# Performance work log

Measured on AMD Instinct MI355X. Metric: run time of the kernel, lower is better.

The kernel has to match this reference:

```python
import math
import jax, jax.numpy as jnp
from jax import lax

D_MODEL = 1024
BATCH = 8
SEQ = 2048
DEPTH = 4
DEC_BATCH = 128
DEC_SEQ = 8
PAST_LEN = 16384

SSD_HEAD_DIM = 64
SSD_HEADS = D_MODEL // SSD_HEAD_DIM
SSD_INNER = SSD_HEADS * SSD_HEAD_DIM
SSD_GROUPS = 2
SSD_STATE = 128
SSD_CONV = 4
SSD_CHUNK = 128
SSD_CONV_DIM = SSD_INNER + 2 * SSD_GROUPS * SSD_STATE
DT_MIN = 0.001
DT_MAX = 0.1
SGU_WIDTH = D_MODEL // 2
SGU_GROUPS = 4
SGU_CHUNK = 128
SGU_GW = SGU_WIDTH // SGU_GROUPS
POOL_WIDTH = D_MODEL // 2
POOL_WINDOWS = (2, 4, 8, 16)
POOL_GROUPS = len(POOL_WINDOWS)
POOL_GW = POOL_WIDTH // POOL_GROUPS
POOL_BUF = max(POOL_WINDOWS) - 1
D_FF = -(-8 * D_MODEL // (3 * 256)) * 256
PLE_DIM = 256
N_BRANCH = 3
EPS = 1e-6
O_Z = 0
O_XBC = O_Z + SSD_INNER
O_DT = O_XBC + SSD_CONV_DIM
O_UV = O_DT + SSD_HEADS
O_POOL = O_UV + 2 * SGU_WIDTH
O_GATE = O_POOL + POOL_WIDTH
IN_DIM = O_GATE + N_BRANCH * D_MODEL


def rmsnorm(x, g):
    xf = x.astype(jnp.float32)
    y = xf * lax.rsqrt(jnp.mean(xf * xf, axis=-1, keepdims=True) + EPS)
    return (y * g.astype(jnp.float32)).astype(x.dtype)


def segsum(a):
    cs = jnp.cumsum(a, axis=-1)
    diff = cs[..., :, None] - cs[..., None, :]
    T = a.shape[-1]
    mask = jnp.tril(jnp.ones((T, T), dtype=bool))
    return jnp.where(mask, diff, -jnp.inf)


def ssd_scan(xdt, da, b, c, h0):
    n, L, H, P = xdt.shape
    G, N = b.shape[2], b.shape[3]
    R = H // G
    Q = min(SSD_CHUNK, L)
    Lp = -(-L // Q) * Q
    pad = Lp - L
    if pad:
        pw = ((0, 0), (0, pad), (0, 0), (0, 0))
        xdt = jnp.pad(xdt, pw)
        b = jnp.pad(b, pw)
        c = jnp.pad(c, pw)
        da = jnp.pad(da, ((0, 0), (0, pad), (0, 0)))
    nc = Lp // Q
    X = xdt.reshape(n, nc, Q, G, R, P)
    A = da.reshape(n, nc, Q, G, R).transpose(0, 3, 4, 1, 2)
    Bc = b.reshape(n, nc, Q, G, N)
    Cc = c.reshape(n, nc, Q, G, N)
    A_cs = jnp.cumsum(A, axis=-1)
    Lmat = jnp.exp(segsum(A))
    CB = jnp.einsum('bclgn,bcsgn->bgcls', Cc, Bc)
    y_diag = jnp.einsum('bgrcls,bcsgrp->bclgrp', CB[:, :, None] * Lmat, X)
    decay_states = jnp.exp(A_cs[..., -1:] - A_cs)
    states = jnp.einsum('bclgn,bgrcl,bclgrp->bcgrpn', Bc, decay_states, X)
    states = jnp.concatenate([h0.reshape(n, 1, G, R, P, N), states], axis=1)
    chunk_tot = jnp.pad(A_cs[..., -1], ((0, 0), (0, 0), (0, 0), (1, 0)))
    decay_chunk = jnp.exp(segsum(chunk_tot))
    new_states = jnp.einsum('bgrzc,bcgrpn->bzgrpn', decay_chunk, states)
    prev_states, final = new_states[:, :-1], new_states[:, -1]
    y_off = jnp.einsum('bclgn,bcgrpn,bgrcl->bclgrp', Cc, prev_states, jnp.exp(A_cs))
    y = (y_diag + y_off).reshape(n, Lp, H, P)[:, :L]
    return y, final.reshape(n, H, P, N)


def ssd_branch(z, xbc, dt_raw, conv_buf, h0, conv_w, conv_b, dt_bias, a_log, d_skip, norm_g):
    n, L, _ = xbc.shape
    dtype = xbc.dtype
    f32 = jnp.float32
    xp = jnp.concatenate([conv_buf.astype(dtype), xbc], axis=1)
    new_conv = xp[:, -(SSD_CONV - 1):]
    acc = xp[:, 0:L] * conv_w[0]
    for k in range(1, SSD_CONV):
        acc = acc + xp[:, k:k + L] * conv_w[k]
    xbc_c = jax.nn.silu((acc + conv_b).astype(f32))
    xs = xbc_c[..., :SSD_INNER].reshape(n, L, SSD_HEADS, SSD_HEAD_DIM)
    bs = xbc_c[..., SSD_INNER:SSD_INNER + SSD_GROUPS * SSD_STATE].reshape(n, L, SSD_GROUPS, SSD_STATE)
    cs = xbc_c[..., SSD_INNER + SSD_GROUPS * SSD_STATE:].reshape(n, L, SSD_GROUPS, SSD_STATE)
    dt = jax.nn.softplus(dt_raw.astype(f32) + dt_bias.astype(f32))
    a = -jnp.exp(a_log.astype(f32))
    y, h_last = ssd_scan(xs * dt[..., None], dt * a, bs, cs, h0.astype(f32))
    y = y + d_skip.astype(f32)[:, None] * xs
    y = y.reshape(n, L, SSD_INNER) * jax.nn.silu(z.astype(f32))
    yg = y.reshape(n, L, SSD_GROUPS, SSD_INNER // SSD_GROUPS)
    yg = yg * lax.rsqrt(jnp.mean(yg * yg, axis=-1, keepdims=True) + EPS)
    y = yg.reshape(n, L, SSD_INNER) * norm_g.astype(f32)
    return y.astype(dtype), new_conv, h_last.astype(h0.dtype)


def sgu_branch(uv, ln_g, ln_b, w_sp, b_sp):
    n, L, _ = uv.shape
    dtype = uv.dtype
    f32 = jnp.float32
    a = jax.nn.gelu(uv.astype(f32))
    u, v = a[..., :SGU_WIDTH], a[..., SGU_WIDTH:]
    mu = jnp.mean(v, axis=-1, keepdims=True)
    var = jnp.mean(jnp.square(v - mu), axis=-1, keepdims=True)
    vn = (v - mu) * lax.rsqrt(var + EPS) * ln_g.astype(f32) + ln_b.astype(f32)
    Lp = -(-L // SGU_CHUNK) * SGU_CHUNK
    vp = jnp.pad(vn, ((0, 0), (0, Lp - L), (0, 0)))
    vc = vp.reshape(n, Lp // SGU_CHUNK, SGU_CHUNK, SGU_GROUPS, SGU_GW)
    wm = w_sp.astype(f32) * jnp.tril(jnp.ones((SGU_CHUNK, SGU_CHUNK), f32))
    s = jnp.einsum('gts,bcsgd->bctgd', wm, vc) + b_sp.astype(f32).T[None, None, :, :, None]
    s = s.reshape(n, Lp, SGU_WIDTH)[:, :L]
    return (u * s).astype(dtype), vn.astype(dtype)


def pool_branch(xc, buf, start, pool_w, pool_scale):
    n, L, C = xc.shape
    f32 = jnp.float32
    xf = xc.astype(f32)
    xp = jnp.concatenate([buf.astype(f32), xf], axis=1)
    new_buf = xp[:, -POOL_BUF:].astype(xc.dtype)
    cs = jnp.concatenate([jnp.zeros((n, 1, C), f32), jnp.cumsum(xp, axis=1)], axis=1)
    pos = start + jnp.arange(L)
    means = []
    for g, w in enumerate(POOL_WINDOWS):
        sl = slice(g * POOL_GW, (g + 1) * POOL_GW)
        hi = cs[:, POOL_BUF + 1:POOL_BUF + 1 + L, sl]
        lo = cs[:, POOL_BUF + 1 - w:POOL_BUF + 1 - w + L, sl]
        cnt = jnp.minimum(pos + 1, w).astype(f32)
        means.append((hi - lo) / cnt[None, :, None])
    pooled = jnp.concatenate(means, axis=-1)
    d = (pooled - xf).reshape(n, L, POOL_GROUPS, POOL_GW)
    y = jnp.einsum('blgc,gcd->blgd', d, pool_w.astype(f32)).reshape(n, L, C) * pool_scale.astype(f32)
    return y.astype(xc.dtype), new_buf


def trunk(x, p, conv_state, ssm_state, pool_state, start, W):
    (norm_mix, w_in, conv_w, conv_b, dt_bias, a_log, d_skip, ssd_norm, sgu_ln_g, sgu_ln_b,
     w_spatial, b_spatial, pool_w, pool_scale, w_br_a, w_br_b, w_br_c, w_out, norm_ffn,
     w_gate_up, w_down, norm_ple, w_ple_gate, w_ple_up, final_norm) = W
    n, L, _ = x.shape
    v_from = ((start + L - 1) // SGU_CHUNK) * SGU_CHUNK - start
    convs, ssms, pools, vrows = [], [], [], []
    for i in range(DEPTH):
        h = rmsnorm(x, norm_mix[i])
        proj = h @ w_in[i]
        ya, c_new, s_new = ssd_branch(proj[..., O_Z:O_XBC], proj[..., O_XBC:O_DT], proj[..., O_DT:O_UV],
                                      conv_state[i], ssm_state[i], conv_w[i], conv_b[i], dt_bias[i],
                                      a_log[i], d_skip[i], ssd_norm[i])
        yb, v_new = sgu_branch(proj[..., O_UV:O_POOL], sgu_ln_g[i], sgu_ln_b[i], w_spatial[i], b_spatial[i])
        yc, p_new = pool_branch(proj[..., O_POOL:O_GATE], pool_state[i], start, pool_w[i], pool_scale[i])
        g = jax.nn.sigmoid(proj[..., O_GATE:].astype(jnp.float32)).astype(x.dtype)
        merged = (g[..., :D_MODEL] * (ya @ w_br_a[i])
                  + g[..., D_MODEL:2 * D_MODEL] * (yb @ w_br_b[i])
                  + g[..., 2 * D_MODEL:] * (yc @ w_br_c[i]))
        x = x + merged @ w_out[i]
        h = rmsnorm(x, norm_ffn[i])
        gu = h @ w_gate_up[i]
        x = x + (jax.nn.silu(gu[..., :D_FF]) * gu[..., D_FF:]) @ w_down[i]
        h = rmsnorm(x, norm_ple[i])
        x = x + (p[i] @ w_ple_up[i]) * jax.nn.sigmoid(h @ w_ple_gate[i])
        convs.append(c_new)
        ssms.append(s_new)
        pools.append(p_new)
        vrows.append(v_new[:, v_from:])
    y = rmsnorm(x, final_norm)
    return y, jnp.stack(convs), jnp.stack(ssms), jnp.stack(pools), jnp.stack(vrows)


def setup_inputs(seed: int = 0) -> dict:
    key = jax.random.key(seed)
    keys = list(jax.random.split(key, 32))
    f32 = jnp.float32

    def nrm(k, shape, scale):
        return jax.random.normal(k, shape, f32) * scale

    x_prompt = nrm(keys[0], (BATCH, SEQ, D_MODEL), 1.0)
    x_sample = nrm(keys[1], (DEC_BATCH, DEC_SEQ, D_MODEL), 1.0)
    state_conv = nrm(keys[2], (DEPTH, DEC_BATCH, SSD_CONV - 1, SSD_CONV_DIM), 1.0)
    state_ssm = nrm(keys[3], (DEPTH, DEC_BATCH, SSD_HEADS, SSD_HEAD_DIM, SSD_STATE), 0.3)
    state_pool = nrm(keys[4], (DEPTH, DEC_BATCH, POOL_BUF, POOL_WIDTH), 1.0)
    p_prompt = nrm(keys[5], (DEPTH, BATCH, SEQ, PLE_DIM), 1.0)
    p_sample = nrm(keys[6], (DEPTH, DEC_BATCH, DEC_SEQ, PLE_DIM), 1.0)
    norm_mix = 1.0 + nrm(keys[7], (DEPTH, D_MODEL), 0.02)
    w_in = nrm(keys[8], (DEPTH, D_MODEL, IN_DIM), D_MODEL ** -0.5)
    conv_w = nrm(keys[9], (DEPTH, SSD_CONV, SSD_CONV_DIM), SSD_CONV ** -0.5)
    conv_b = nrm(keys[10], (DEPTH, SSD_CONV_DIM), 0.02)
    dt0 = jnp.exp(jax.random.uniform(keys[11], (DEPTH, SSD_HEADS), f32, math.log(DT_MIN), math.log(DT_MAX)))
    dt_bias = dt0 + jnp.log(-jnp.expm1(-dt0))
    a_log = jnp.log(jax.random.uniform(keys[12], (DEPTH, SSD_HEADS), f32, 1.0, 16.0))
    d_skip = 1.0 + nrm(keys[13], (DEPTH, SSD_HEADS), 0.02)
    ssd_norm = 1.0 + nrm(keys[14], (DEPTH, SSD_INNER), 0.02)
    sgu_ln_g = 1.0 + nrm(keys[15], (DEPTH, SGU_WIDTH), 0.02)
    sgu_ln_b = nrm(keys[16], (DEPTH, SGU_WIDTH), 0.02)
    w_spatial = nrm(keys[17], (DEPTH, SGU_GROUPS, SGU_CHUNK, SGU_CHUNK), SGU_CHUNK ** -0.5)
# ... rest of the reference not shown
```

## Files before the change

kernel.hip:

```cpp
#include <hip/hip_runtime.h>
#include <hip/hip_cooperative_groups.h>
#include <cstdio>
namespace cg = cooperative_groups;

#define LAS __attribute__((address_space(3)))
typedef unsigned short bf16_t;
typedef unsigned char uchar;
typedef short bf16x8 __attribute__((ext_vector_type(8)));
typedef float f32x4 __attribute__((ext_vector_type(4)));
typedef unsigned u32x4 __attribute__((ext_vector_type(4)));
typedef unsigned u32x2 __attribute__((ext_vector_type(2)));

#ifndef MULTI_LAUNCH
#define MULTI_LAUNCH 0
#endif

constexpr int MT = 17408, MPR = 16384, DM = 1024, NPROJ = 7168, NIN = 7424, DFF = 2816;
constexpr float EPS = 1e-6f;
constexpr int NTHR = 512;
constexpr int LDS_BYTES = 143360;
constexpr int C_Z = 0, C_XBC = 1024, C_U = 2560, C_V = 3072, C_POOL = 3584, C_GA = 4096, C_GB = 5120, C_GC = 6144;
constexpr size_t al256(size_t x) { return (x + 255) & ~(size_t)255; }
constexpr size_t WS_WIN = 0;
constexpr size_t WS_WBR = WS_WIN + (size_t)4 * NIN * 1024 * 2;
constexpr size_t WS_WOUT = WS_WBR + (size_t)4 * 1024 * 2048 * 2;
constexpr size_t WS_WGU = WS_WOUT + (size_t)4 * 1024 * 1024 * 2;
constexpr size_t WS_WDN = WS_WGU + (size_t)4 * 5632 * 1024 * 2;
constexpr size_t WS_WPG = WS_WDN + (size_t)4 * 1024 * 2816 * 2;
constexpr size_t WS_WPU = WS_WPG + (size_t)4 * 1024 * 1024 * 2;
constexpr size_t WS_X = WS_WPU + (size_t)4 * 1024 * 256 * 2;
constexpr size_t WS_XN = WS_X + (size_t)MT * 1024 * 4;
constexpr size_t WS_RSS = WS_XN + (size_t)MT * 1024 * 2;
constexpr size_t WS_PROJ = al256(WS_RSS + (size_t)13 * MT * 16 * 4);
constexpr size_t WS_DT = WS_PROJ + (size_t)MT * NPROJ * 2;
constexpr size_t WS_Y = WS_DT + (size_t)MT * 16 * 4;
constexpr size_t WS_SSQ = WS_Y + (size_t)MT * 2048 * 2;
constexpr size_t WS_MRG = WS_SSQ + (size_t)MT * 16 * 4;
constexpr size_t WS_ACT = WS_MRG + (size_t)MT * 1024 * 2;
constexpr size_t WS_UP = WS_ACT + (size_t)MT * DFF * 2;
constexpr size_t WS_PBF = WS_UP + (size_t)4 * MT * 1024 * 2;
constexpr size_t WS_XN2 = WS_PBF + (size_t)4 * MT * 256 * 2;
constexpr size_t WS_BAR = WS_XN2 + (size_t)MT * 1024 * 2;
constexpr size_t WS_END = WS_BAR + 16384;
constexpr size_t O_Y = 0;
constexpr size_t O_CONVP = (size_t)MT * 1024;
constexpr size_t O_SSMP = O_CONVP + (size_t)4 * 8 * 3 * 1536;
constexpr size_t O_POOLP = O_SSMP + (size_t)4 * 8 * 16 * 64 * 128;
constexpr size_t O_VP = O_POOLP + (size_t)4 * 8 * 15 * 512;
constexpr size_t O_CONVS = O_VP + (size_t)4 * 8 * 128 * 512;
constexpr size_t O_SSMS = O_CONVS + (size_t)4 * 128 * 3 * 1536;
constexpr size_t O_POOLS = O_SSMS + (size_t)4 * 128 * 16 * 64 * 128;
constexpr size_t O_VS = O_POOLS + (size_t)4 * 128 * 15 * 512;
constexpr size_t O_END = O_VS + (size_t)4 * 128 * 8 * 512;

struct Params {
    const float* in[32];
    float* out;
    uchar* ws;
    int ph_lo, ph_hi;
};
enum { I_XP = 0, I_XS, I_SCONV, I_SSSM, I_SPOOL, I_PP, I_PS, I_NMIX, I_WIN, I_CONVW, I_CONVB, I_DTB, I_ALOG, I_DSKIP, I_SSDN, I_LNG, I_LNB, I_WSP, I_BSP,
       I_POOLW, I_POOLS, I_WBRA, I_WBRB, I_WBRC, I_WOUT, I_NFFN, I_WGU, I_WDN, I_NPLE, I_WPG, I_WPU, I_FN };


__device__ __forceinline__ int launder_s(int i) { asm volatile("" : "+s"(i)); return i; }
__device__ __forceinline__ int launder_v(int i) { asm volatile("" : "+v"(i)); return i; }
template <class T> __device__ __forceinline__ T* launder_p(T* p) { asm volatile("" : "+s"(p)); return p; }
__device__ __forceinline__ size_t launder_z() { size_t z = 0; asm volatile("" : "+s"(z)); return z; }
typedef const float __attribute__((address_space(1)))* gcf_t;
#define PIN(i) ((const float*)(gcf_t)(P.in[launder_s(i)]))
#define TIDX launder_v((int)threadIdx.x)
#define BIDX launder_s((int)blockIdx.x)
#define GDIM launder_s((int)gridDim.x)
__device__ __forceinline__ unsigned cvt_pk_bf16(float lo, float hi) { unsigned r; asm("v_cvt_pk_bf16_f32 %0, %1, %2" : "=v"(r) : "v"(lo), "v"(hi)); return r; }
__device__ __forceinline__ float bf_lo(unsigned w) { return __uint_as_float(w << 16); }
__device__ __forceinline__ float bf_hi(unsigned w) { return __uint_as_float(w & 0xffff0000u); }
__device__ __forceinline__ float bf1(bf16_t b) { return __uint_as_float(((unsigned)b) << 16); }
__device__ __forceinline__ float frcp(float x) { return __builtin_amdgcn_rcpf(x); }
__device__ __forceinline__ float sigmoidf_(float x) { return frcp(1.0f + __expf(-x)); }
__device__ __forceinline__ float siluf_(float x) { return x * sigmoidf_(x); }
__device__ __forceinline__ float gelu_tanh(float x) { const float u = 1.5957691216057308f * (x + 0.044715f * x * x * x); return x * sigmoidf_(u); }
__device__ __forceinline__ float softplusf_(float x) {
    const float e = __expf(-fabsf(x));
    const float l = e < 0.03f ? e * (1.0f - e * (0.5f - e * (0.33333334f - e * 0.25f))) : __logf(1.0f + e);
    return fmaxf(x, 0.f) + l;
}
__device__ __forceinline__ float shx(float v, int m) { return __shfl_xor(v, m, 64); }

__device__ __forceinline__ float rownorm(const float* rssp, int row) {
    const f32x4 a = *(const f32x4*)(rssp + (size_t)row * 16), b = *(const f32x4*)(rssp + (size_t)row * 16 + 4), c = *(const f32x4*)(rssp + (size_t)row * 16 + 8), d = *(const f32x4*)(rssp + (size_t)row * 16 + 12);
    const float s = ((a[0] + a[1]) + (a[2] + a[3])) + ((b[0] + b[1]) + (b[2] + b[3])) + ((c[0] + c[1]) + (c[2] + c[3])) + ((d[0] + d[1]) + (d[2] + d[3]));
    return rsqrtf(s * (1.0f / 1024.0f) + EPS);
}
constexpr int BM = 256, BK = 64, HALF = 128, HTB = HALF * BK * 2, NXCD = 8, WGM = 8;
__device__ __forceinline__ int lds_byte(int r, int c) { const int st = (r >> 4) * 2 + (c >> 5), rr = r & 15, cc = c & 31, ob = rr * 64 + cc * 2; return st * 1024 + (ob ^ (((ob >> 9) & 1) << 5)); }
__device__ __forceinline__ void stage_rc(int b, int& R, int& C) { const int st = b / 1024, sb = b % 1024, swz = sb ^ (((sb >> 9) & 1) << 5); R = (st >> 1) * 16 + swz / 64; C = (st & 1) * 32 + (swz % 64) / 2; }
// ... 317 lines not shown
            const int c = tid & 127, nq = (tid >> 7) * 16;
            float a[16];
#pragma unroll
            for (int i = 0; i < 16; ++i) a[i] = 0.f;
            for (int d = 0; d < 128; ++d) { const float pw = PW[c * 129 + d];
#pragma unroll
                for (int i = 0; i < 16; ++i) a[i] += pw * WC[d * 64 + nq + i]; }
            bf16_t* dst = (bf16_t*)(ws + WS_WBR) + (size_t)l * 1024 * 2048;
#pragma unroll
            for (int i = 0; i < 16; ++i) dst[(size_t)(n0 + nq + i) * 2048 + 1536 + g * 128 + c] = (bf16_t)(cvt_pk_bf16(a[i], 0.f) & 0xffffu);
        }
    }
    {
        const int lane = tid & 63, wv = tid >> 6;
        float* X = (float*)(ws + WS_X); bf16_t* XN = (bf16_t*)(ws + WS_XN); float* RSS = (float*)(ws + WS_RSS);
        const float* g0 = PIN(I_NMIX);
        for (int row = bid * 8 + wv; row < MT; row += G * 8) {
            const float* src = row < MPR ? PIN(I_XP) + (size_t)row * 1024 : PIN(I_XS) + (size_t)(row - MPR) * 1024;
            float ss = 0.f;
#pragma unroll
            for (int i = 0; i < 4; ++i) { const int col = i * 256 + lane * 4; const f32x4 v = *(const f32x4*)(src + col); const f32x4 gg = *(const f32x4*)(g0 + col);
                *(f32x4*)(X + (size_t)row * 1024 + col) = v; ss += v[0] * v[0] + v[1] * v[1] + v[2] * v[2] + v[3] * v[3];
                u32x2 o; o.x = cvt_pk_bf16(v[0] * gg[0], v[1] * gg[1]); o.y = cvt_pk_bf16(v[2] * gg[2], v[3] * gg[3]); *(u32x2*)(XN + (size_t)row * 1024 + col) = o; }
#pragma unroll
            for (int s = 1; s < 64; s <<= 1) ss += shx(ss, s);
            if (lane < 16) RSS[(size_t)row * 16 + lane] = lane == 0 ? ss : 0.f;
        }
    }
    {
        bf16_t* PBF = (bf16_t*)(ws + WS_PBF);
        const size_t n4 = (size_t)4 * MT * 256 / 4;
        for (size_t i = (size_t)bid * NTHR + tid; i < n4; i += (size_t)G * NTHR) {
            const size_t e = i * 4; const int l = (int)(e / ((size_t)MT * 256)); const size_t rem = e % ((size_t)MT * 256); const int row = (int)(rem >> 8), col = (int)(rem & 255);
            const float* src = row < MPR ? PIN(I_PP) + ((size_t)l * MPR + row) * 256 + col : PIN(I_PS) + ((size_t)l * 1024 + (row - MPR)) * 256 + col;
            const f32x4 v = *(const f32x4*)src; u32x2 o; o.x = cvt_pk_bf16(v[0], v[1]); o.y = cvt_pk_bf16(v[2], v[3]); *(u32x2*)(PBF + e) = o;
        }
    }
}

constexpr int L_CS = 0, L_BS = 34816, L_BDT = 69632, L_XT = 104448, L_SB = 121856, L_SC = 139264;
__device__ __forceinline__ int xbc_chan(int cc, int h, int g) { return cc < 64 ? h * 64 + cc : (cc < 192 ? 1024 + g * 128 + (cc - 64) : 1280 + g * 128 + (cc - 192)); }

__device__ __forceinline__ void ssd_prompt(LAS uchar* lds, const Params& P, int l, int b, int h) {
    const int tid = TIDX, lane = tid & 63, w = tid >> 6, fr = lane & 15, fq = lane >> 4, g = h >> 3;
    const bf16_t* PROJ = (const bf16_t*)((P.ws + launder_z()) + WS_PROJ); const float* DT = (const float*)((P.ws + launder_z()) + WS_DT);
    bf16_t* Y = (bf16_t*)((P.ws + launder_z()) + WS_Y); float* SSQ = (float*)((P.ws + launder_z()) + WS_SSQ);
    const float a_h = -__expf(PIN(I_ALOG)[l * 16 + h]), dtb = PIN(I_DTB)[l * 16 + h], Dh = PIN(I_DSKIP)[l * 16 + h];
    f32x4 S[4];
#pragma unroll
    for (int i = 0; i < 4; ++i) S[i] = (f32x4){0.f, 0.f, 0.f, 0.f};
    const int wu = __builtin_amdgcn_readfirstlane(w);
    const bf16_t* xsrc = PROJ + (size_t)(b * 2048) * NPROJ + C_XBC;
    const float* cwp = PIN(I_CONVW) + (size_t)l * 4 * 1536; const float* cbp = PIN(I_CONVB) + (size_t)l * 1536;
    float dN0 = 0.f, dN1 = 0.f;
#define SSD_LD1(cc, i, dst) do { const int ch_ = xbc_chan((8 * (i) + wu) * 8, h, g); \
            _Pragma("unroll") for (int k = 0; k < 5; ++k) { const int pos = (cc) * 128 + 2 * lane - 3 + k; \
                dst[k] = (u32x4){0u, 0u, 0u, 0u}; if (pos >= 0) dst[k] = *(const u32x4*)(xsrc + (size_t)pos * NPROJ + ch_); } } while (0)
#define SSD_DTLOAD(cc) do { if (w == 0) { dN0 = DT[(size_t)(b * 2048 + (cc) * 128 + 2 * lane) * 16 + h]; dN1 = DT[(size_t)(b * 2048 + (cc) * 128 + 2 * lane + 1) * 16 + h]; } } while (0)
#define SSD_SCAL(sb) do { if (w == 0) { LAS float* acs_ = (LAS float*)(lds + L_SC + (sb) * 2048); \
            const float d0 = softplusf_(dN0 + dtb), d1 = softplusf_(dN1 + dtb); const float a0 = d0 * a_h, a1 = d1 * a_h; float inc = a0 + a1; \
            _Pragma("unroll") for (int s = 1; s < 64; s <<= 1) { const float o = __shfl_up(inc, s, 64); if (lane >= s) inc += o; } \
            const float tot = __shfl(inc, 63, 64); const float c1 = inc, c0 = inc - a1; \
            acs_[2 * lane] = c0; acs_[2 * lane + 1] = c1; acs_[128 + 2 * lane] = d0; acs_[128 + 2 * lane + 1] = d1; \
            acs_[256 + 2 * lane] = __expf(c0); acs_[256 + 2 * lane + 1] = __expf(c1); acs_[384 + 2 * lane] = __expf(tot - c0) * d0; acs_[384 + 2 * lane + 1] = __expf(tot - c1) * d1; } } while (0)
#define SSD_CONV(sb, cc) do { const int lr = 2 * launder_v(lane); const LAS float* decdt_ = (const LAS float*)(lds + L_SC + (sb) * 2048) + 384; \
        u32x4 xr[2][5]; SSD_LD1(cc, 0, xr[0]); \
        _Pragma("unroll") for (int i = 0; i < 5; ++i) { const int cgx = 8 * i + wu; const int ch_ = xbc_chan(cgx * 8, h, g); \
            if (i < 4) SSD_LD1(cc, i + 1, xr[(i + 1) & 1]); \
            float xf[5][8]; \
            _Pragma("unroll") for (int k = 0; k < 5; ++k) { const u32x4 v = xr[i & 1][k]; \
                xf[k][0] = bf_lo(v.x); xf[k][1] = bf_hi(v.x); xf[k][2] = bf_lo(v.y); xf[k][3] = bf_hi(v.y); xf[k][4] = bf_lo(v.z); xf[k][5] = bf_hi(v.z); xf[k][6] = bf_lo(v.w); xf[k][7] = bf_hi(v.w); } \
            float o0[8], o1[8]; \
            _Pragma("unroll") for (int j = 0; j < 8; ++j) { \
                const float w0 = cwp[ch_ + j], w1 = cwp[1536 + ch_ + j], w2 = cwp[3072 + ch_ + j], w3 = cwp[4608 + ch_ + j]; \
                const float bb = cbp[ch_ + j]; \
                o0[j] = siluf_(bb + w0 * xf[0][j] + w1 * xf[1][j] + w2 * xf[2][j] + w3 * xf[3][j]); \
                o1[j] = siluf_(bb + w0 * xf[1][j] + w1 * xf[2][j] + w2 * xf[3][j] + w3 * xf[4][j]); } \
            if (cgx < 8) { _Pragma("unroll") for (int j = 0; j < 8; ++j) *(LAS unsigned*)(lds + L_XT + (cgx * 8 + j) * PB + lr * 2) = cvt_pk_bf16(o0[j], o1[j]); } \
            else if (cgx < 24) { const int n0 = (cgx - 8) * 8; const float s0 = decdt_[lr], s1 = decdt_[lr + 1]; \
                u32x4 q; q.x = cvt_pk_bf16(o0[0], o0[1]); q.y = cvt_pk_bf16(o0[2], o0[3]); q.z = cvt_pk_bf16(o0[4], o0[5]); q.w = cvt_pk_bf16(o0[6], o0[7]); *(LAS u32x4*)(lds + L_BS + lr * PB + n0 * 2) = q; \
                q.x = cvt_pk_bf16(o1[0], o1[1]); q.y = cvt_pk_bf16(o1[2], o1[3]); q.z = cvt_pk_bf16(o1[4], o1[5]); q.w = cvt_pk_bf16(o1[6], o1[7]); *(LAS u32x4*)(lds + L_BS + (lr + 1) * PB + n0 * 2) = q; \
                _Pragma("unroll") for (int j = 0; j < 8; ++j) *(LAS unsigned*)(lds + L_BDT + (n0 + j) * PB + lr * 2) = cvt_pk_bf16(o0[j] * s0, o1[j] * s1); } \
            else { const int n0 = (cgx - 24) * 8; \
                u32x4 q; q.x = cvt_pk_bf16(o0[0], o0[1]); q.y = cvt_pk_bf16(o0[2], o0[3]); q.z = cvt_pk_bf16(o0[4], o0[5]); q.w = cvt_pk_bf16(o0[6], o0[7]); *(LAS u32x4*)(lds + L_CS + lr * PB + n0 * 2) = q; \
                q.x = cvt_pk_bf16(o1[0], o1[1]); q.y = cvt_pk_bf16(o1[2], o1[3]); q.z = cvt_pk_bf16(o1[4], o1[5]); q.w = cvt_pk_bf16(o1[6], o1[7]); *(LAS u32x4*)(lds + L_CS + (lr + 1) * PB + n0 * 2) = q; } } } while (0)

    __syncthreads();
    SSD_DTLOAD(0);
    SSD_SCAL(0);
    __syncthreads();
    SSD_CONV(0, 0);
#pragma unroll 1
    for (int c = 0; c < 16; ++c) {
        const int grow0 = b * 2048 + c * 128, sb = c & 1;
        LAS float* acs = (LAS float*)(lds + L_SC + sb * 2048); LAS float* dtv = acs + 128; LAS float* eacs = acs + 256;
        __syncthreads();
        if (c < 15) SSD_DTLOAD(c + 1);
        const int lrow = 16 * w + fr, row = grow0 + lrow;
        u32x2 zz[4];
#pragma unroll
        for (int ni = 0; ni < 4; ++ni) zz[ni] = *(const u32x2*)(PROJ + (size_t)row * NPROJ + C_Z + h * 64 + ni * 16 + 4 * fq);
        if (c < 15) SSD_SCAL(sb ^ 1);
        {
            f32x4 cb[8];
#pragma unroll
            for (int i = 0; i < 8; ++i) cb[i] = (f32x4){0.f, 0.f, 0.f, 0.f};
            wmma<8, 4>(lds + L_CS + w * 16 * PB, lds + L_BS, PB, cb, fr, fq);
            __syncthreads();
            const float al = acs[lrow];
#pragma unroll
            for (int ni = 0; ni < 8; ++ni) { const int s0 = ni * 16 + 4 * fq; float mv[4];
#pragma unroll
                for (int e = 0; e < 4; ++e) { const int s = s0 + e; const float dd = fminf(al - acs[s], 0.f); mv[e] = (s <= lrow) ? cb[ni][e] * __expf(dd) * dtv[s] : 0.f; }
                u32x2 o; o.x = cvt_pk_bf16(mv[0], mv[1]); o.y = cvt_pk_bf16(mv[2], mv[3]); *(LAS u32x2*)(lds + L_BS + lrow * PB + s0 * 2) = o; }
        }
        __syncthreads();
        {
            f32x4 y[4];
#pragma unroll
            for (int i = 0; i < 4; ++i) y[i] = (f32x4){0.f, 0.f, 0.f, 0.f};
            if (c > 0) { wmma<4, 4>(lds + L_CS + w * 16 * PB, lds + L_SB, PB, y, fr, fq); const float ea = eacs[lrow];
#pragma unroll
                for (int i = 0; i < 4; ++i) y[i] = y[i] * ea; }
            wmma<4, 4>(lds + L_BS + w * 16 * PB, lds + L_XT, PB, y, fr, fq);
            float ssq = 0.f;
#pragma unroll
            for (int ni = 0; ni < 4; ++ni) { const int p0 = ni * 16 + 4 * fq;
                const f32x4 ng = *(const f32x4*)(PIN(I_SSDN) + (size_t)l * 1024 + h * 64 + p0);
                float zf[4] = {bf_lo(zz[ni].x), bf_hi(zz[ni].x), bf_lo(zz[ni].y), bf_hi(zz[ni].y)}; float ov[4];
#pragma unroll
// ... 174 lines not shown
    const int b = tile >> 4, pos0 = (tile & 15) * 128 + rsg * 16; const size_t rbase = (size_t)b * 2048;
    float S[8];
#pragma unroll
    for (int j = 0; j < 8; ++j) S[j] = 0.f;
    for (int k = 1; k < wdw; ++k) { const int pos = pos0 - k; if (pos >= 0) { const u32x4 v = *(const u32x4*)(PROJ + (rbase + pos) * NPROJ + C_POOL + ch0);
        S[0] += bf_lo(v.x); S[1] += bf_hi(v.x); S[2] += bf_lo(v.y); S[3] += bf_hi(v.y); S[4] += bf_lo(v.z); S[5] += bf_hi(v.z); S[6] += bf_lo(v.w); S[7] += bf_hi(v.w); } }
#pragma unroll 1
    for (int t = 0; t < 16; ++t) { const int pos = pos0 + t;
        const u32x4 v = *(const u32x4*)(PROJ + (rbase + pos) * NPROJ + C_POOL + ch0);
        const float x[8] = {bf_lo(v.x), bf_hi(v.x), bf_lo(v.y), bf_hi(v.y), bf_lo(v.z), bf_hi(v.z), bf_lo(v.w), bf_hi(v.w)};
        const float ic = 1.0f / (float)min(pos + 1, wdw); float d[8];
#pragma unroll
        for (int j = 0; j < 8; ++j) { S[j] += x[j]; d[j] = S[j] * ic - x[j]; }
        u32x4 o; o.x = cvt_pk_bf16(d[0], d[1]); o.y = cvt_pk_bf16(d[2], d[3]); o.z = cvt_pk_bf16(d[4], d[5]); o.w = cvt_pk_bf16(d[6], d[7]);
        *(u32x4*)(Y + (rbase + pos) * 2048 + 1536 + ch0) = o;
        const int po = pos - wdw + 1;
        if (po >= 0) { const u32x4 q = *(const u32x4*)(PROJ + (rbase + po) * NPROJ + C_POOL + ch0);
            S[0] -= bf_lo(q.x); S[1] -= bf_hi(q.x); S[2] -= bf_lo(q.y); S[3] -= bf_hi(q.y); S[4] -= bf_lo(q.z); S[5] -= bf_hi(q.z); S[6] -= bf_lo(q.w); S[7] -= bf_hi(q.w); } }
}
__device__ __forceinline__ void pool_sample(const Params& P, int l, int si) {
    const int tid = TIDX, cgp = tid & 63, ch0 = cgp * 8, wdw = 2 << (cgp >> 4), b = si * 8 + (tid >> 6);
    const bf16_t* PROJ = (const bf16_t*)((P.ws + launder_z()) + WS_PROJ); bf16_t* Y = (bf16_t*)((P.ws + launder_z()) + WS_Y);
    const float* buf = PIN(I_SPOOL) + (size_t)(l * 128 + b) * 15 * 512 + ch0;
    const size_t rbase = (size_t)MPR + b * 8;
    float S[8];
#pragma unroll
    for (int j = 0; j < 8; ++j) S[j] = 0.f;
    for (int k = 1; k < wdw; ++k) { const f32x4 a = *(const f32x4*)(buf + (size_t)(15 - k) * 512), c = *(const f32x4*)(buf + (size_t)(15 - k) * 512 + 4);
        S[0] += a[0]; S[1] += a[1]; S[2] += a[2]; S[3] += a[3]; S[4] += c[0]; S[5] += c[1]; S[6] += c[2]; S[7] += c[3]; }
    const float ic = 1.0f / (float)wdw;
#pragma unroll 1
    for (int t = 0; t < 8; ++t) {
        const u32x4 v = *(const u32x4*)(PROJ + (rbase + t) * NPROJ + C_POOL + ch0);
        const float x[8] = {bf_lo(v.x), bf_hi(v.x), bf_lo(v.y), bf_hi(v.y), bf_lo(v.z), bf_hi(v.z), bf_lo(v.w), bf_hi(v.w)}; float d[8];
#pragma unroll
        for (int j = 0; j < 8; ++j) { S[j] += x[j]; d[j] = S[j] * ic - x[j]; }
        u32x4 o; o.x = cvt_pk_bf16(d[0], d[1]); o.y = cvt_pk_bf16(d[2], d[3]); o.z = cvt_pk_bf16(d[4], d[5]); o.w = cvt_pk_bf16(d[6], d[7]);
        *(u32x4*)(Y + (rbase + t) * 2048 + 1536 + ch0) = o;
        const int po = t - wdw + 1;
        if (po >= 0) { const u32x4 q = *(const u32x4*)(PROJ + (rbase + po) * NPROJ + C_POOL + ch0);
            S[0] -= bf_lo(q.x); S[1] -= bf_hi(q.x); S[2] -= bf_lo(q.y); S[3] -= bf_hi(q.y); S[4] -= bf_lo(q.z); S[5] -= bf_hi(q.z); S[6] -= bf_lo(q.w); S[7] -= bf_hi(q.w); }
        else { const f32x4 a = *(const f32x4*)(buf + (size_t)(15 + po) * 512), c = *(const f32x4*)(buf + (size_t)(15 + po) * 512 + 4);
            S[0] -= a[0]; S[1] -= a[1]; S[2] -= a[2]; S[3] -= a[3]; S[4] -= c[0]; S[5] -= c[1]; S[6] -= c[2]; S[7] -= c[3]; } }
}
constexpr int NC_CP = 8 * 3 * 1536, NC_CS = 128 * 3 * 1536, NC_PP = 8 * 15 * 512, NC_PS = 128 * 15 * 512, NC_ALL = NC_CP + NC_CS + NC_PP + NC_PS;
__device__ __forceinline__ void state_copy(const Params& P, int l, int item) {
    const bf16_t* PROJ = (const bf16_t*)((P.ws + launder_z()) + WS_PROJ);
    for (int j = 0; j < 16; ++j) { int e = item * 8192 + j * NTHR + TIDX; if (e >= NC_ALL) return;
        if (e < NC_CP) { const int ch = e % 1536, k = (e / 1536) % 3, b = e / 4608; (P.out + launder_z())[O_CONVP + (size_t)l * NC_CP + e] = bf1(PROJ[(size_t)(b * 2048 + 2045 + k) * NPROJ + C_XBC + ch]); continue; } e -= NC_CP;
        if (e < NC_CS) { const int ch = e % 1536, k = (e / 1536) % 3, b = e / 4608; (P.out + launder_z())[O_CONVS + (size_t)l * NC_CS + e] = bf1(PROJ[(size_t)(MPR + b * 8 + 5 + k) * NPROJ + C_XBC + ch]); continue; } e -= NC_CS;
        if (e < NC_PP) { const int ch = e % 512, k = (e / 512) % 15, b = e / 7680; (P.out + launder_z())[O_POOLP + (size_t)l * NC_PP + e] = bf1(PROJ[(size_t)(b * 2048 + 2033 + k) * NPROJ + C_POOL + ch]); continue; } e -= NC_PP;
        { const int ch = e % 512, k = (e / 512) % 15, b = e / 7680;
          (P.out + launder_z())[O_POOLS + (size_t)l * NC_PS + e] = k < 7 ? PIN(I_SPOOL)[((size_t)(l * 128 + b) * 15 + 8 + k) * 512 + ch] : bf1(PROJ[(size_t)(MPR + b * 8 + (k - 7)) * NPROJ + C_POOL + ch]); }
    }
}

__device__ __forceinline__ void phase_mixer(LAS uchar* lds, const Params& P, int l) {
    const int G = GDIM, bid = BIDX;
    constexpr int N_B = 1024, N_C = 512, N_D = 128, N_E = 128, N_E2 = 16, N_F = (NC_ALL + 8191) / 8192;
    constexpr int N_REST = N_B + N_C + N_D + N_E + N_E2 + N_F;
    if (G > 128) { if (bid < 128) ssd_prompt(lds, P, l, bid >> 4, bid & 15); }
    else { for (int i = bid; i < 128; i += G) ssd_prompt(lds, P, l, i >> 4, i & 15); }
    unsigned* ctr = (unsigned*)((P.ws + launder_z()) + WS_BAR) + 3584 + 64 * l;
    volatile LAS unsigned* bc = (volatile LAS unsigned*)(lds + LDS_BYTES) + 2;
    for (;;) {
        __syncthreads();
        if (TIDX == 0) bc[0] = __hip_atomic_fetch_add(ctr, 1u, __ATOMIC_RELAXED, __HIP_MEMORY_SCOPE_AGENT);
        __syncthreads();
        int j = (int)bc[0];
        if (j >= N_REST) break;
        if (j < N_C) { sgu_prompt(lds, P, l, j >> 6, (j >> 2) & 15, j & 3); continue; } j -= N_C;
        if (j < N_B) { ssd_sample(lds, P, l, j >> 3, j & 7); continue; } j -= N_B;
        if (j < N_D) { sgu_sample(lds, P, l, j); continue; } j -= N_D;
        if (j < N_E) { pool_prompt(P, j); continue; } j -= N_E;
        if (j < N_E2) { pool_sample(P, l, j); continue; } j -= N_E2;
        state_copy(P, l, j);
    }
}


#define XB_TMO      128
#define XB_XCNT(j)  (256  + 64 * (j))
#define XB_XSUB(j)  (1280 + 64 * (j))
#define XB_XGEN(j)  (2304 + 64 * (j))
#define XB_TOP      3328
#define XB_TOPGEN   3392
#define XCD_BAR_WORDS 3456
#define XB_SPIN_CAP (1u << 20)
__device__ __forceinline__ unsigned xb_ld(unsigned* p)              { return __hip_atomic_load(p, __ATOMIC_RELAXED, __HIP_MEMORY_SCOPE_AGENT); }
__device__ __forceinline__ unsigned xb_add(unsigned* p, unsigned v) { return __hip_atomic_fetch_add(p, v, __ATOMIC_RELAXED, __HIP_MEMORY_SCOPE_AGENT); }
__device__ __forceinline__ unsigned xb_xcc_id() { return (unsigned)__builtin_amdgcn_s_getreg((3 << 11) | 20) & 0xFu; }
#define XB_SPIN(cond, bar) do { unsigned _sp = 0; while (cond) { __builtin_amdgcn_s_sleep(1); \
    if ((++_sp & 255u) == 0u) { if (xb_ld(&(bar)[XB_TMO])) break; if (_sp > XB_SPIN_CAP) { atomicAdd(&(bar)[XB_TMO], 1u); break; } } } } while (0)
struct XcdBarrier { unsigned* bar; unsigned x; volatile LAS unsigned* st; };
__device__ __forceinline__ XcdBarrier xcd_barrier_post(unsigned* bar, volatile LAS unsigned* st) {
    XcdBarrier b; b.bar = bar; b.x = xb_xcc_id(); b.st = st;
    if (threadIdx.x == 0) (void)xb_add(&bar[XB_XCNT(b.x)], 1u);
    return b;
}
__device__ __forceinline__ void xcd_barrier_complete(unsigned* bar, unsigned x, unsigned& nloc, unsigned& nx) {
    const unsigned G = gridDim.x * gridDim.y * gridDim.z;
    unsigned sum, cnt, mine, sp = 0u;
    for (;;) {
        sum = 0u; cnt = 0u; mine = 0u;
#pragma unroll
        for (unsigned j = 0; j < 16; ++j) { const unsigned c = xb_ld(&bar[XB_XCNT(j)]); sum += c; cnt += (c > 0u) ? 1u : 0u; mine = (j == x) ? c : mine; }
        if (sum == G) break;
        __builtin_amdgcn_s_sleep(1);
        if ((++sp & 255u) == 0u) { if (xb_ld(&bar[XB_TMO])) break; if (sp > XB_SPIN_CAP) { atomicAdd(&bar[XB_TMO], 1u); break; } }
    }
    nloc = mine > 0u ? mine : 1u; nx = cnt > 0u ? cnt : 1u;
}
__device__ __forceinline__ void xcd_barrier(const XcdBarrier& b) {
    asm volatile("s_waitcnt vmcnt(0)" ::: "memory");
    __syncthreads();
    if (threadIdx.x == 0) {
        unsigned* bar = b.bar + launder_z(); const unsigned bx = (unsigned)launder_s((int)b.x);
        __builtin_amdgcn_s_waitcnt(0);
        unsigned nloc = b.st[0], nx = b.st[1];
        if (nloc == 0u) { xcd_barrier_complete(bar, bx, nloc, nx); b.st[0] = nloc; b.st[1] = nx; }
        const unsigned old = xb_add(&bar[XB_XSUB(bx)], 1u);
        const unsigned gen = old / nloc;
        if (old + 1u == (gen + 1u) * nloc) {
            __builtin_amdgcn_fence(__ATOMIC_RELEASE, "agent");
            asm volatile("s_waitcnt vmcnt(0)" ::: "memory");
            const unsigned og = xb_add(&bar[XB_TOP], 1u);
            const unsigned tg = og / nx;
            if (og + 1u == (tg + 1u) * nx) xb_add(&bar[XB_TOPGEN], 1u);
            else XB_SPIN(xb_ld(&bar[XB_TOPGEN]) == tg, bar);
            __builtin_amdgcn_fence(__ATOMIC_ACQUIRE, "agent");
            xb_add(&bar[XB_XGEN(bx)], 1u);
            asm volatile("s_waitcnt vmcnt(0)" ::: "memory");
        } else {
            XB_SPIN(xb_ld(&bar[XB_XGEN(bx)]) == gen, bar);
            __builtin_amdgcn_fence(__ATOMIC_ACQUIRE, "agent");
            asm volatile("s_waitcnt vmcnt(0)" ::: "memory");
        }
    }
    __syncthreads();
}

__device__ __forceinline__ void run_phase(LAS uchar* lds, const Params& P, int ph) {
    uchar* ws = (P.ws + launder_z());
    float* RSS = (float*)(ws + WS_RSS);
    if (ph == 0) { phase_pre(lds, P); return; }
    if (ph == 30) {
        const int tid = TIDX, lane = tid & 63, wv = tid >> 6; const float* X = (const float*)(ws + WS_X); const float* fg = PIN(I_FN);
        for (int row = BIDX * 8 + wv; row < MT; row += GDIM * 8) { const float r = rownorm(RSS + (size_t)12 * MT * 16, row);
#pragma unroll
            for (int i = 0; i < 4; ++i) { const int col = i * 256 + lane * 4; const f32x4 v = *(const f32x4*)(X + (size_t)row * 1024 + col), gg = *(const f32x4*)(fg + col);
                *(f32x4*)((P.out + launder_z()) + O_Y + (size_t)row * 1024 + col) = (f32x4){v[0] * r * gg[0], v[1] * r * gg[1], v[2] * r * gg[2], v[3] * r * gg[3]}; } }
        return; }
    const int l = ph >= 2 ? (ph - 2) / 7 : 0, s = ph >= 2 ? (ph - 2) % 7 : -1;
    if (s == 1) { phase_mixer(lds, P, l); return; }
    bf16_t* xn_cur = (bf16_t*)(ws + ((l & 1) ? WS_XN2 : WS_XN)); bf16_t* xn_alt = (bf16_t*)(ws + ((l & 1) ? WS_XN : WS_XN2));
#define GINIT GPh g; g.G = GDIM; g.c = BIDX; g.nseg = 1; g.nlay = 1; g.a_lay = 0; g.b_lay = 0; g.nM = MT / 256; \
    g.rss = nullptr; g.rss_next = nullptr; g.gnext = nullptr; g.X = (float*)(ws + WS_X); g.XN = xn_alt; g.O = nullptr; g.DT = (float*)(ws + WS_DT); \
    g.PROJ = (const bf16_t*)(ws + WS_PROJ); g.SSQ = (const float*)(ws + WS_SSQ); g.UPB = nullptr; \
    g.A = xn_cur; g.lda = 1024; g.ldb = 1024; g.K = 1024; g.nN = 4;
    switch (s) {
    case -1: { GINIT g.A = (const bf16_t*)(ws + WS_PBF); g.Bt = (const bf16_t*)(ws + WS_WPU); g.lda = 256; g.ldb = 256; g.K = 256; g.nlay = 4; g.a_lay = (size_t)MT * 256; g.b_lay = (size_t)1024 * 256;
        g.O = (bf16_t*)(ws + WS_UP); gemm_phase<EPI_UP>(lds, g); } break;
    case 0: { GINIT g.Bt = (const bf16_t*)(ws + WS_WIN) + (size_t)l * NIN * 1024; g.nN = NIN / 256;
        g.rss = RSS + (size_t)(3 * l) * MT * 16; g.O = (bf16_t*)(ws + WS_PROJ); gemm_phase<EPI_P1>(lds, g); } break;
    case 2: { GINIT g.A = (const bf16_t*)(ws + WS_Y); g.Bt = (const bf16_t*)(ws + WS_WBR) + (size_t)l * 1024 * 2048; g.lda = 2048; g.ldb = 2048; g.K = 512; g.nseg = 4;
        g.O = (bf16_t*)(ws + WS_MRG); g.nM = 64; gemm_phase<EPI_P3>(lds, g); mini_gemm<EPI_P3>(lds, g); } break;
    case 3: { GINIT g.A = (const bf16_t*)(ws + WS_MRG); g.Bt = (const bf16_t*)(ws + WS_WOUT) + (size_t)l * 1024 * 1024;
        g.rss_next = RSS + (size_t)(3 * l + 1) * MT * 16; g.gnext = PIN(I_NFFN) + (size_t)l * 1024; g.nM = 64; gemm_phase<EPI_P4>(lds, g); mini_gemm<EPI_P4>(lds, g); } break;
    case 4: { GINIT g.A = xn_alt; g.Bt = (const bf16_t*)(ws + WS_WGU) + (size_t)l * 5632 * 1024; g.nN = 22;
        g.rss = RSS + (size_t)(3 * l + 1) * MT * 16; g.O = (bf16_t*)(ws + WS_ACT); gemm_phase<EPI_P5>(lds, g); } break;
    case 5: { GINIT g.A = (const bf16_t*)(ws + WS_ACT); g.Bt = (const bf16_t*)(ws + WS_WDN) + (size_t)l * 1024 * DFF; g.lda = DFF; g.ldb = DFF; g.K = DFF;
        g.XN = xn_cur; g.rss_next = RSS + (size_t)(3 * l + 2) * MT * 16; g.gnext = PIN(I_NPLE) + (size_t)l * 1024; g.nM = 64; gemm_phase<EPI_P6>(lds, g); mini_gemm<EPI_P6>(lds, g); } break;
    default: { GINIT g.Bt = (const bf16_t*)(ws + WS_WPG) + (size_t)l * 1024 * 1024;
        g.rss = RSS + (size_t)(3 * l + 2) * MT * 16; g.rss_next = RSS + (size_t)(3 * l + 3) * MT * 16; g.gnext = l < 3 ? PIN(I_NMIX) + (size_t)(l + 1) * 1024 : PIN(I_FN);
        g.UPB = (const bf16_t*)(ws + WS_UP) + (size_t)l * MT * 1024; g.nM = 64; gemm_phase<EPI_P7>(lds, g); mini_gemm<EPI_P7>(lds, g); } break;
    }
#undef GINIT
}

__global__ void __launch_bounds__(NTHR, 2) hybrid_fwd(Params P) {
    extern __shared__ __attribute__((aligned(16))) uchar smem[];
    LAS uchar* lds = (LAS uchar*)smem;
    cg::grid_group grid = cg::this_grid();
    volatile LAS unsigned* st = (volatile LAS unsigned*)(lds + LDS_BYTES);
    if (threadIdx.x < 4) st[threadIdx.x] = 0u;
    __syncthreads();
    const XcdBarrier xbar = xcd_barrier_post((unsigned*)(P.ws + WS_BAR), st);
    for (int ph = P.ph_lo; ph < P.ph_hi; ++ph) {
        int nrep_ = 1;
#ifdef PROBE_REP
        { const int s_ = ph >= 2 && ph < 30 ? (ph - 2) % 7 : (ph == 0 ? 7 : (ph == 1 ? 8 : 9)); if ((PROBE_REP >> s_) & 1) nrep_ = 2; }
#endif
#pragma unroll 1
        for (int r_ = 0; r_ < nrep_; ++r_) { run_phase(lds, P, ph); __syncthreads(); }
        if (ph + 1 < P.ph_hi) {
            if (ph == P.ph_lo) {
                asm volatile("s_waitcnt vmcnt(0)" ::: "memory");
                __syncthreads();
                if (threadIdx.x < 64) { __builtin_amdgcn_fence(__ATOMIC_RELEASE, "agent"); asm volatile("s_waitcnt vmcnt(0)" ::: "memory"); }
                __syncthreads();
                grid.sync();
                if (threadIdx.x < 64) { __builtin_amdgcn_fence(__ATOMIC_ACQUIRE, "agent"); asm volatile("s_waitcnt vmcnt(0)" ::: "memory"); }
                __syncthreads();
            } else xcd_barrier(xbar);
        }
    }
}
// ... 28 lines not shown
```

Baseline: 6.132 ms.

## Precompute B/C causal conv once per layer instead of per SSD head

Adds a pre-pass before the mixer phase that computes the depthwise causal conv plus SiLU on the grouped B/C channels of the prompt once and stores them in a new workspace buffer. The per-head SSD prompt routine then loads the finished B/C rows instead of recomputing the conv for every head (8 heads share each group). This removes redundant loads and conv arithmetic, but adds an extra global write/read pass and an additional XCD barrier inside the phase.

```diff
diff --git a/kernel.hip b/kernel.hip
--- a/kernel.hip
+++ b/kernel.hip
@@ -41,7 +41,8 @@
 constexpr size_t WS_PBF = WS_UP + (size_t)4 * MT * 1024 * 2;
 constexpr size_t WS_XN2 = WS_PBF + (size_t)4 * MT * 256 * 2;
 constexpr size_t WS_BAR = WS_XN2 + (size_t)MT * 1024 * 2;
-constexpr size_t WS_END = WS_BAR + 16384;
+constexpr size_t WS_CBC = WS_BAR + 16384;
+constexpr size_t WS_END = WS_CBC + (size_t)MPR * 512 * 2;
 constexpr size_t O_Y = 0;
 constexpr size_t O_CONVP = (size_t)MT * 1024;
 constexpr size_t O_SSMP = O_CONVP + (size_t)4 * 8 * 3 * 1536;
@@ -465,10 +466,13 @@
     const int wu = __builtin_amdgcn_readfirstlane(w);
     const bf16_t* xsrc = PROJ + (size_t)(b * 2048) * NPROJ + C_XBC;
     const float* cwp = PIN(I_CONVW) + (size_t)l * 4 * 1536; const float* cbp = PIN(I_CONVB) + (size_t)l * 1536;
+    const bf16_t* CBC = (const bf16_t*)((P.ws + launder_z()) + WS_CBC);
     float dN0 = 0.f, dN1 = 0.f;
-#define SSD_LD1(cc, i, dst) do { const int ch_ = xbc_chan((8 * (i) + wu) * 8, h, g); \
+#define SSD_LD1(cc, i, dst) do { if ((i) == 0) { const int ch_ = h * 64 + wu * 8; \
             _Pragma("unroll") for (int k = 0; k < 5; ++k) { const int pos = (cc) * 128 + 2 * lane - 3 + k; \
-                dst[k] = (u32x4){0u, 0u, 0u, 0u}; if (pos >= 0) dst[k] = *(const u32x4*)(xsrc + (size_t)pos * NPROJ + ch_); } } while (0)
+                dst[k] = (u32x4){0u, 0u, 0u, 0u}; if (pos >= 0) dst[k] = *(const u32x4*)(xsrc + (size_t)pos * NPROJ + ch_); } } \
+        else { const int cgx_ = 8 * (i) + wu; const int col_ = cgx_ < 24 ? g * 128 + (cgx_ - 8) * 8 : 256 + g * 128 + (cgx_ - 24) * 8; \
+            const bf16_t* cs_ = CBC + ((size_t)b * 2048 + (cc) * 128 + 2 * lane) * 512 + col_; dst[0] = *(const u32x4*)cs_; dst[1] = *(const u32x4*)(cs_ + 512); } } while (0)
 #define SSD_DTLOAD(cc) do { if (w == 0) { dN0 = DT[(size_t)(b * 2048 + (cc) * 128 + 2 * lane) * 16 + h]; dN1 = DT[(size_t)(b * 2048 + (cc) * 128 + 2 * lane + 1) * 16 + h]; } } while (0)
 #define SSD_SCAL(sb) do { if (w == 0) { LAS float* acs_ = (LAS float*)(lds + L_SC + (sb) * 2048); \
             const float d0 = softplusf_(dN0 + dtb), d1 = softplusf_(dN1 + dtb); const float a0 = d0 * a_h, a1 = d1 * a_h; float inc = a0 + a1; \
@@ -481,14 +485,15 @@
         _Pragma("unroll") for (int i = 0; i < 5; ++i) { const int cgx = 8 * i + wu; const int ch_ = xbc_chan(cgx * 8, h, g); \
             if (i < 4) SSD_LD1(cc, i + 1, xr[(i + 1) & 1]); \
             float xf[5][8]; \
-            _Pragma("unroll") for (int k = 0; k < 5; ++k) { const u32x4 v = xr[i & 1][k]; \
+            _Pragma("unroll") for (int k = 0; k < (i == 0 ? 5 : 2); ++k) { const u32x4 v = xr[i & 1][k]; \
                 xf[k][0] = bf_lo(v.x); xf[k][1] = bf_hi(v.x); xf[k][2] = bf_lo(v.y); xf[k][3] = bf_hi(v.y); xf[k][4] = bf_lo(v.z); xf[k][5] = bf_hi(v.z); xf[k][6] = bf_lo(v.w); xf[k][7] = bf_hi(v.w); } \
             float o0[8], o1[8]; \
-            _Pragma("unroll") for (int j = 0; j < 8; ++j) { \
+            if (i == 0) { _Pragma("unroll") for (int j = 0; j < 8; ++j) { \
                 const float w0 = cwp[ch_ + j], w1 = cwp[1536 + ch_ + j], w2 = cwp[3072 + ch_ + j], w3 = cwp[4608 + ch_ + j]; \
                 const float bb = cbp[ch_ + j]; \
                 o0[j] = siluf_(bb + w0 * xf[0][j] + w1 * xf[1][j] + w2 * xf[2][j] + w3 * xf[3][j]); \
-                o1[j] = siluf_(bb + w0 * xf[1][j] + w1 * xf[2][j] + w2 * xf[3][j] + w3 * xf[4][j]); } \
+                o1[j] = siluf_(bb + w0 * xf[1][j] + w1 * xf[2][j] + w2 * xf[3][j] + w3 * xf[4][j]); } } \
+            else { _Pragma("unroll") for (int j = 0; j < 8; ++j) { o0[j] = xf[0][j]; o1[j] = xf[1][j]; } } \
             if (cgx < 8) { _Pragma("unroll") for (int j = 0; j < 8; ++j) *(LAS unsigned*)(lds + L_XT + (cgx * 8 + j) * PB + lr * 2) = cvt_pk_bf16(o0[j], o1[j]); } \
             else if (cgx < 24) { const int n0 = (cgx - 8) * 8; const float s0 = decdt_[lr], s1 = decdt_[lr + 1]; \
                 u32x4 q; q.x = cvt_pk_bf16(o0[0], o0[1]); q.y = cvt_pk_bf16(o0[2], o0[3]); q.z = cvt_pk_bf16(o0[4], o0[5]); q.w = cvt_pk_bf16(o0[6], o0[7]); *(LAS u32x4*)(lds + L_BS + lr * PB + n0 * 2) = q; \
@@ -769,6 +774,32 @@
         if (e < NC_PP) { const int ch = e % 512, k = (e / 512) % 15, b = e / 7680; (P.out + launder_z())[O_POOLP + (size_t)l * NC_PP + e] = bf1(PROJ[(size_t)(b * 2048 + 2033 + k) * NPROJ + C_POOL + ch]); continue; } e -= NC_PP;
         { const int ch = e % 512, k = (e / 512) % 15, b = e / 7680;
           (P.out + launder_z())[O_POOLS + (size_t)l * NC_PS + e] = k < 7 ? PIN(I_SPOOL)[((size_t)(l * 128 + b) * 15 + 8 + k) * 512 + ch] : bf1(PROJ[(size_t)(MPR + b * 8 + (k - 7)) * NPROJ + C_POOL + ch]); }
+    }
+}
+
+__device__ __forceinline__ void phase_convbc(const Params& P, int l) {
+    const int tid = TIDX, lane = tid & 63, w = __builtin_amdgcn_readfirstlane(tid >> 6);
+    const bf16_t* PROJ = (const bf16_t*)((P.ws + launder_z()) + WS_PROJ); bf16_t* CBC = (bf16_t*)((P.ws + launder_z()) + WS_CBC);
+    const float* cwp = PIN(I_CONVW) + (size_t)l * 4 * 1536; const float* cbp = PIN(I_CONVB) + (size_t)l * 1536;
+    for (int it = BIDX; it < 256; it += GDIM) {
+        const int tile = it >> 1, half = it & 1, b = tile >> 4, c = tile & 15;
+        const bf16_t* xsrc = PROJ + (size_t)(b * 2048) * NPROJ + C_XBC + 1024 + half * 256;
+#pragma unroll 1
+        for (int i = 0; i < 4; ++i) {
+            const int cg = i * 8 + w, ch = 1024 + half * 256 + cg * 8;
+            float xf[5][8];
+#pragma unroll
+            for (int k = 0; k < 5; ++k) { const int pos = c * 128 + 2 * lane - 3 + k; u32x4 v = (u32x4){0u, 0u, 0u, 0u}; if (pos >= 0) v = *(const u32x4*)(xsrc + (size_t)pos * NPROJ + cg * 8);
+                xf[k][0] = bf_lo(v.x); xf[k][1] = bf_hi(v.x); xf[k][2] = bf_lo(v.y); xf[k][3] = bf_hi(v.y); xf[k][4] = bf_lo(v.z); xf[k][5] = bf_hi(v.z); xf[k][6] = bf_lo(v.w); xf[k][7] = bf_hi(v.w); }
+            float o0[8], o1[8];
+#pragma unroll
+            for (int j = 0; j < 8; ++j) { const float w0 = cwp[ch + j], w1 = cwp[1536 + ch + j], w2 = cwp[3072 + ch + j], w3 = cwp[4608 + ch + j], bb = cbp[ch + j];
+                o0[j] = siluf_(bb + w0 * xf[0][j] + w1 * xf[1][j] + w2 * xf[2][j] + w3 * xf[3][j]);
+                o1[j] = siluf_(bb + w0 * xf[1][j] + w1 * xf[2][j] + w2 * xf[3][j] + w3 * xf[4][j]); }
+            const size_t row = (size_t)b * 2048 + c * 128 + 2 * lane;
+            u32x4 q; q.x = cvt_pk_bf16(o0[0], o0[1]); q.y = cvt_pk_bf16(o0[2], o0[3]); q.z = cvt_pk_bf16(o0[4], o0[5]); q.w = cvt_pk_bf16(o0[6], o0[7]); *(u32x4*)(CBC + row * 512 + half * 256 + cg * 8) = q;
+            q.x = cvt_pk_bf16(o1[0], o1[1]); q.y = cvt_pk_bf16(o1[2], o1[3]); q.z = cvt_pk_bf16(o1[4], o1[5]); q.w = cvt_pk_bf16(o1[6], o1[7]); *(u32x4*)(CBC + (row + 1) * 512 + half * 256 + cg * 8) = q;
+        }
     }
 }
 
@@ -869,7 +900,7 @@
                 *(f32x4*)((P.out + launder_z()) + O_Y + (size_t)row * 1024 + col) = (f32x4){v[0] * r * gg[0], v[1] * r * gg[1], v[2] * r * gg[2], v[3] * r * gg[3]}; } }
         return; }
     const int l = ph >= 2 ? (ph - 2) / 7 : 0, s = ph >= 2 ? (ph - 2) % 7 : -1;
-    if (s == 1) { phase_mixer(lds, P, l); return; }
+    if (s == 1) { phase_convbc(P, l); { XcdBarrier xb; xb.bar = (unsigned*)(ws + WS_BAR); xb.x = xb_xcc_id(); xb.st = (volatile LAS unsigned*)(lds + LDS_BYTES); xcd_barrier(xb); } phase_mixer(lds, P, l); return; }
     bf16_t* xn_cur = (bf16_t*)(ws + ((l & 1) ? WS_XN2 : WS_XN)); bf16_t* xn_alt = (bf16_t*)(ws + ((l & 1) ? WS_XN : WS_XN2));
 #define GINIT GPh g; g.G = GDIM; g.c = BIDX; g.nseg = 1; g.nlay = 1; g.a_lay = 0; g.b_lay = 0; g.nM = MT / 256; \
     g.rss = nullptr; g.rss_next = nullptr; g.gnext = nullptr; g.X = (float*)(ws + WS_X); g.XN = xn_alt; g.O = nullptr; g.DT = (float*)(ws + WS_DT); \
```

Result: faster. 5.909 ms (-3.6%).
